# Optimization experiments

Hardware: AMD Instinct MI355X
Metric: run time of the kernel (lower is better)

Reference implementation:

```python
"""Hybrid decoder layer: parallel head groups (Hymba-style) of a causal multi-scale pooling mixer,
an S5 diagonal state-space mixer and a 4-head cross-attention into memory tokens, all fed by one
combined input projection, each branch SiLU-gated (Mamba-style), concatenated into one output
projection, wrapped in sandwich RMSNorm (Gemma-2 style).

Inputs:  x   (BATCH, SEQ, D_MODEL) float32 residual stream
         mem (BATCH, N_MEM, D_MODEL) float32 memory tokens
         per-layer parameters stacked along a leading DEPTH axis
Output:  (BATCH, SEQ, D_MODEL)
"""
import math
import jax, jax.numpy as jnp
from jax import lax

D_MODEL = 1024
BATCH = 32
SEQ = 2048
DEPTH = 1

MIX_W = D_MODEL
POOL_W = (3 * D_MODEL) // 8
SSM_W = (3 * D_MODEL) // 8
ATT_W = D_MODEL - POOL_W - SSM_W
IN_W = 2 * MIX_W
POOL_WINDOWS = (2, 4, 8, 16)
POOL_GROUPS = len(POOL_WINDOWS)
POOL_GW = POOL_W // POOL_GROUPS
SSM_GROUP = 16
SSM_NG = SSM_W // SSM_GROUP
SSM_N = 64
DT_MIN = 1e-3
DT_MAX = 1e-1
N_MEM = 256
MEM_HEADS = 4
MEM_HD = ATT_W // MEM_HEADS
EPS = 1e-6


def rmsnorm(x, g):
    xf = x.astype(jnp.float32)
    xf = xf * lax.rsqrt(jnp.mean(xf * xf, axis=-1, keepdims=True) + EPS)
    return (xf * g.astype(jnp.float32)).astype(x.dtype)


def pool_mixer(u, w_pool, pool_scale):
    """Causal multi-scale average pooling minus identity, per-group linear map, per-channel scale.
    u: (B, L, POOL_W)"""
    b, l, _ = u.shape
    uf = u.astype(jnp.float32)
    cs0 = jnp.concatenate([jnp.zeros((b, 1, POOL_W), jnp.float32), jnp.cumsum(uf, axis=1)], axis=1)
    pos = jnp.arange(1, l + 1, dtype=jnp.float32)[None, :, None]
    outs = []
    for gi, w in enumerate(POOL_WINDOWS):
        sl = slice(gi * POOL_GW, (gi + 1) * POOL_GW)
        c = cs0[..., sl]
        lower = jnp.concatenate([jnp.zeros((b, w - 1, POOL_GW), jnp.float32), c[:, :l - w + 1]], axis=1)
        mean = (c[:, 1:] - lower) / jnp.minimum(pos, float(w))
        outs.append(jnp.einsum('blc,cd->bld', mean - uf[..., sl], w_pool[gi].astype(jnp.float32)))
    y = jnp.concatenate(outs, axis=-1) * pool_scale.astype(jnp.float32)
    return y.astype(u.dtype)


def _ssm_combine(e1, e2):
    a1, b1 = e1
    a2, b2 = e2
    return a1 * a2, a2 * b1 + b2


def s5_mixer(u, a_re, a_im, log_dt, b_re, b_im, c_re, c_im, d_skip, w_glu):
    """S5 complex-diagonal MIMO SSM per channel group, ZOH discretisation, parallel scan, GLU.
    u: (B, L, SSM_W)"""
    bsz, l, _ = u.shape
    f32 = jnp.float32
    uf = u.astype(f32).reshape(bsz, l, SSM_NG, SSM_GROUP)
    lam = lax.complex(a_re.astype(f32), a_im.astype(f32))
    dt = jnp.exp(log_dt.astype(f32))[:, None]
    lam_bar = jnp.exp(lam * dt)
    b_mat = lax.complex(b_re.astype(f32), b_im.astype(f32))
    c_mat = lax.complex(c_re.astype(f32), c_im.astype(f32))
    b_bar = ((lam_bar - 1.0) / lam)[..., None] * b_mat
    bu = jnp.einsum('blgc,gnc->blgn', uf.astype(jnp.complex64), b_bar)
    lam_all = jnp.broadcast_to(lam_bar, bu.shape)
    _, hs = lax.associative_scan(_ssm_combine, (lam_all, bu), axis=1)
    y = jnp.einsum('blgn,gcn->blgc', hs, c_mat).real + d_skip.astype(f32).reshape(SSM_NG, SSM_GROUP) * uf
    y = jax.nn.gelu(y.reshape(bsz, l, SSM_W))
    z = y @ w_glu.astype(f32)
    out = z[..., :SSM_W] * jax.nn.sigmoid(z[..., SSM_W:])
    return out.astype(u.dtype)


def memory_attention(q, mem, g_mem, w_kv):
    """4-head cross-attention from every position into the fixed memory tokens.
    q: (B, L, ATT_W), mem: (B, N_MEM, D_MODEL)"""
    bsz, l, _ = q.shape
    m = rmsnorm(mem, g_mem)
    kv = m @ w_kv
    k = kv[..., :ATT_W].reshape(bsz, -1, MEM_HEADS, MEM_HD).astype(jnp.float32)
    v = kv[..., ATT_W:].reshape(bsz, -1, MEM_HEADS, MEM_HD).astype(jnp.float32)
    qh = q.reshape(bsz, l, MEM_HEADS, MEM_HD).astype(jnp.float32)
    s = jnp.einsum('blhd,bmhd->bhlm', qh, k) * (MEM_HD ** -0.5)
    p = jax.nn.softmax(s, axis=-1)
    o = jnp.einsum('bhlm,bmhd->blhd', p, v).reshape(bsz, l, ATT_W)
    return o.astype(q.dtype)


def setup_inputs(seed: int = 0) -> dict:
    key = jax.random.key(seed)
    ks = jax.random.split(key, 20)
    f32 = jnp.float32
    nrm = lambda k, shape, s: jax.random.normal(k, shape, f32) * s
    n_idx = jnp.arange(SSM_N, dtype=f32)
    a_re = -0.5 + nrm(ks[5], (DEPTH, SSM_NG, SSM_N), 1e-2)
    a_im = math.pi * n_idx[None, None, :] + nrm(ks[6], (DEPTH, SSM_NG, SSM_N), 1e-2)
    log_dt = jax.random.uniform(ks[7], (DEPTH, SSM_NG), f32, math.log(DT_MIN), math.log(DT_MAX))
    return {
        "x": nrm(ks[0], (BATCH, SEQ, D_MODEL), 1.0),
        "mem": nrm(ks[1], (BATCH, N_MEM, D_MODEL), 1.0),
        "g_pre": 1.0 + nrm(ks[2], (DEPTH, D_MODEL), 0.02),
        "w_in": nrm(ks[3], (DEPTH, D_MODEL, IN_W), D_MODEL ** -0.5),
        "w_pool": nrm(ks[4], (DEPTH, POOL_GROUPS, POOL_GW, POOL_GW), POOL_GW ** -0.5),
        "pool_scale": 1.0 + nrm(ks[8], (DEPTH, POOL_W), 0.02),
        "a_re": a_re,
        "a_im": a_im,
        "log_dt": log_dt,
        "b_re": nrm(ks[9], (DEPTH, SSM_NG, SSM_N, SSM_GROUP), (2 * SSM_GROUP) ** -0.5),
        "b_im": nrm(ks[10], (DEPTH, SSM_NG, SSM_N, SSM_GROUP), (2 * SSM_GROUP) ** -0.5),
        "c_re": nrm(ks[11], (DEPTH, SSM_NG, SSM_GROUP, SSM_N), (2 * SSM_N) ** -0.5),
        "c_im": nrm(ks[12], (DEPTH, SSM_NG, SSM_GROUP, SSM_N), (2 * SSM_N) ** -0.5),
        "d_skip": nrm(ks[13], (DEPTH, SSM_W), 1.0),
        "w_glu": nrm(ks[14], (DEPTH, SSM_W, 2 * SSM_W), SSM_W ** -0.5),
        "g_mem": 1.0 + nrm(ks[15], (DEPTH, D_MODEL), 0.02),
        "w_kv": nrm(ks[16], (DEPTH, D_MODEL, 2 * ATT_W), D_MODEL ** -0.5),
        "w_out": nrm(ks[17], (DEPTH, MIX_W, D_MODEL), MIX_W ** -0.5),
        "g_post": 1.0 + nrm(ks[18], (DEPTH, D_MODEL), 0.02),
    }


def reference(x, mem, g_pre, w_in, w_pool, pool_scale, a_re, a_im, log_dt, b_re, b_im,
              c_re, c_im, d_skip, w_glu, g_mem, w_kv, w_out, g_post):
    for i in range(DEPTH):
        h = rmsnorm(x, g_pre[i])
        proj = h @ w_in[i]
        val, gate = proj[..., :MIX_W], proj[..., MIX_W:]
        u_pool = val[..., :POOL_W]
        u_ssm = val[..., POOL_W:POOL_W + SSM_W]
        q = val[..., POOL_W + SSM_W:]
        y_pool = pool_mixer(u_pool, w_pool[i], pool_scale[i])
        y_ssm = s5_mixer(u_ssm, a_re[i], a_im[i], log_dt[i], b_re[i], b_im[i],
                         c_re[i], c_im[i], d_skip[i], w_glu[i])
        y_att = memory_attention(q, mem, g_mem[i], w_kv[i])
        y = jnp.concatenate([y_pool, y_ssm, y_att], axis=-1) * jax.nn.silu(gate)
        out = y @ w_out[i]
        x = x + rmsnorm(out, g_post[i])
    return x
```

## Files before the change

kernel.hip:

```cpp
#include <hip/hip_runtime.h>
#include <hip/hip_cooperative_groups.h>
#include <cstdio>
#include <cstdint>
namespace cg = cooperative_groups;

#ifndef ONE_LAUNCH
#define ONE_LAUNCH 1
#endif

#define LAS __attribute__((address_space(3)))
typedef unsigned short bf16_t;
typedef short bf16x8 __attribute__((ext_vector_type(8)));
typedef float f32x4 __attribute__((ext_vector_type(4)));
typedef unsigned u32x4 __attribute__((ext_vector_type(4)));
typedef unsigned u32x2 __attribute__((ext_vector_type(2)));

constexpr int NB = 32, SEQ = 2048, DM = 1024, NTOK = NB * SEQ;
constexpr int POOLW = 384, SSMW = 384, ATTW = 256, INW = 2048;
constexpr int NG = 24, SN = 64, SG = 16;
constexpr int CT = 32, NCH = SEQ / CT, NRC = NB * NCH;
constexpr int UK = CT * SG;
constexpr int UROW = NG * 640 + 64;
constexpr int NMEM = 256, NH = 4, HD = 64;
constexpr float EPS = 1e-6f;
// ... 214 lines not shown
#pragma unroll
                        for (int j = 0; j < 4; ++j) { p[j * NMEM] = f2bf(v0[j]); p[(4 + j) * NMEM] = f2bf(v1[j]); } }
                }
        }
    }
};
struct EpiS2 {
    static constexpr bool PERM = true;
    bf16_t* YB;
    __device__ __forceinline__ void operator()(const Acc& acc, const Unit& u, int wr, int wc, int fr, int fq) const {
#pragma unroll
        for (int bj = 0; bj < 2; ++bj) {
            const int j0 = u.pn * BM + 128 * bj + 32 * wc + 8 * fq, t = j0 >> 4, cp = j0 & 15;
#pragma unroll
            for (int ai = 0; ai < 2; ++ai)
#pragma unroll
                for (int m = 0; m < 4; ++m) {
                    const int row = u.pm * BM + ai * HALF + wr * 64 + m * 16 + fr;
                    f32x4 v0 = acc[ai][bj][m][0], v1 = acc[ai][bj][m][1];
#pragma unroll
                    for (int j = 0; j < 4; ++j) { v0[j] = gelu_tanh_f(v0[j]); v1[j] = gelu_tanh_f(v1[j]); }
                    *(u32x4*)(YB + ((size_t)row * CT + t) * SSMW + u.aux * SG + cp) = pack8(v0, v1);
                }
        }
    }
};
struct EpiGlu {
    static constexpr bool PERM = true;
    const bf16_t* PROJ; bf16_t* GB;
    __device__ __forceinline__ void operator()(const Acc& acc, const Unit& u, int wr, int wc, int fr, int fq) const {
        const int jj0 = (u.pn * BM + 32 * wc + 8 * fq) >> 1;
        const unsigned row0 = (unsigned)(u.pm * BM + wr * 64 + fr);
        const unsigned goff0 = (row0 * INW + 1024 + 384 + jj0) * 2u, ooff0 = (row0 * DM + 384 + jj0) * 2u;
#pragma unroll
        for (int ai = 0; ai < 2; ++ai)
#pragma unroll
            for (int m = 0; m < 4; ++m) {
                const unsigned goff = goff0 + (unsigned)(ai * HALF + m * 16) * INW * 2u, ooff = ooff0 + (unsigned)(ai * HALF + m * 16) * DM * 2u;
#pragma unroll
                for (int bj = 0; bj < 2; ++bj) {
                    const f32x4 z1 = acc[ai][bj][m][0], z2 = acc[ai][bj][m][1];
                    const u32x2 sg = *(const u32x2*)((const char*)PROJ + (goff + 128u * bj));
                    const float o0 = z1[0] * sigmoid_f(z2[0]) * bf_lo(sg.x), o1 = z1[1] * sigmoid_f(z2[1]) * bf_hi(sg.x);
                    const float o2 = z1[2] * sigmoid_f(z2[2]) * bf_lo(sg.y), o3 = z1[3] * sigmoid_f(z2[3]) * bf_hi(sg.y);
                    u32x2 w; w.x = cvt_pk_bf16(o0, o1); w.y = cvt_pk_bf16(o2, o3);
                    *(u32x2*)((char*)GB + (ooff + 128u * bj)) = w;
                }
                asm volatile("" ::: "memory");
            }
    }
};
struct EpiOut {
    static constexpr bool PERM = true;
    bf16_t* OB; float* SSQ;
    __device__ __forceinline__ void operator()(const Acc& acc, const Unit& u, int wr, int wc, int fr, int fq) const {
#pragma unroll
        for (int ai = 0; ai < 2; ++ai)
#pragma unroll
            for (int m = 0; m < 4; ++m) {
                const int row = u.pm * BM + ai * HALF + wr * 64 + m * 16 + fr;
                float s = 0.f;
#pragma unroll
                for (int bj = 0; bj < 2; ++bj) {
                    const int col0 = u.pn * BM + 128 * bj + 32 * wc + 8 * fq;
                    const f32x4 v0 = acc[ai][bj][m][0], v1 = acc[ai][bj][m][1];
                    s += (v0[0] * v0[0] + v0[1] * v0[1]) + (v0[2] * v0[2] + v0[3] * v0[3]) + (v1[0] * v1[0] + v1[1] * v1[1]) + (v1[2] * v1[2] + v1[3] * v1[3]);
                    *(u32x4*)(OB + (size_t)row * DM + col0) = pack8(v0, v1);
                }
                s += __shfl_xor(s, 16); s += __shfl_xor(s, 32);
                if (fq == 0) SSQ[(size_t)row * 16 + u.pn * 4 + wc] = s;
            }
    }
};
}


#define XB_TMO      128
#define XB_XCNT(j)  (256  + 64 * (j))
#define XB_XSUB(j)  (1280 + 64 * (j))
#define XB_XGEN(j)  (2304 + 64 * (j))
#define XB_TOP      3328
// ... 35 lines not shown
        const unsigned old = xb_add(&bar[XB_XSUB(b.x)], 1u);
        const unsigned gen = old / nloc;
        if (old + 1u == (gen + 1u) * nloc) {
            __builtin_amdgcn_fence(__ATOMIC_RELEASE, "agent");
            asm volatile("s_waitcnt vmcnt(0)" ::: "memory");
            const unsigned og = xb_add(&bar[XB_TOP], 1u);
            const unsigned tg = og / nx;
            if (og + 1u == (tg + 1u) * nx) xb_add(&bar[XB_TOPGEN], 1u);
            else XB_SPIN(xb_ld(&bar[XB_TOPGEN]) == tg, bar);
            __builtin_amdgcn_fence(__ATOMIC_ACQUIRE, "agent");
            xb_add(&bar[XB_XGEN(b.x)], 1u);
            asm volatile("s_waitcnt vmcnt(0)" ::: "memory");
        } else {
            XB_SPIN(xb_ld(&bar[XB_XGEN(b.x)]) == gen, bar);
            __builtin_amdgcn_fence(__ATOMIC_ACQUIRE, "agent");
            asm volatile("s_waitcnt vmcnt(0)" ::: "memory");
        }
    }
    __syncthreads();
}

struct Args {
    const float* x; const float* mem; const float* g_pre; const float* w_in; const float* w_pool; const float* pool_scale;
    const float* a_re; const float* a_im; const float* log_dt; const float* b_re; const float* b_im; const float* c_re; const float* c_im;
    const float* d_skip; const float* w_glu; const float* g_mem; const float* w_kv; const float* w_out; const float* g_post;
    float* out; unsigned char* ws; int ph_lo, ph_hi;
};

__device__ __forceinline__ float wave_sum(float v) {
    v += __shfl_xor(v, 32); v += __shfl_xor(v, 16); v += __shfl_xor(v, 8); v += __shfl_xor(v, 4); v += __shfl_xor(v, 2); v += __shfl_xor(v, 1); return v;
}

__device__ __forceinline__ void rmsnorm_rows(const float* src, const float* g, bf16_t* dst, int nrows, int gwave, int nwaves, int lane) {
    for (int row = 2 * gwave; row < nrows; row += 2 * nwaves) {
        const f32x4* p0 = (const f32x4*)(src + (size_t)row * DM); const f32x4* p1 = p0 + DM / 4;
        f32x4 v0[4], v1[4]; float ss0 = 0.f, ss1 = 0.f;
#pragma unroll
        for (int i = 0; i < 4; ++i) { v0[i] = p0[lane + 64 * i]; v1[i] = p1[lane + 64 * i]; }
#pragma unroll
        for (int i = 0; i < 4; ++i) { ss0 += (v0[i][0] * v0[i][0] + v0[i][1] * v0[i][1]) + (v0[i][2] * v0[i][2] + v0[i][3] * v0[i][3]);
                                      ss1 += (v1[i][0] * v1[i][0] + v1[i][1] * v1[i][1]) + (v1[i][2] * v1[i][2] + v1[i][3] * v1[i][3]); }
        ss0 = wave_sum(ss0); ss1 = wave_sum(ss1);
        const float rs0 = rsqrtf(ss0 * (1.0f / DM) + EPS), rs1 = rsqrtf(ss1 * (1.0f / DM) + EPS);
#pragma unroll
        for (int i = 0; i < 4; ++i) { const f32x4 gv = ((const f32x4*)g)[lane + 64 * i];
            u32x2 w; w.x = cvt_pk_bf16(v0[i][0] * rs0 * gv[0], v0[i][1] * rs0 * gv[1]); w.y = cvt_pk_bf16(v0[i][2] * rs0 * gv[2], v0[i][3] * rs0 * gv[3]);
            *(u32x2*)(dst + (size_t)row * DM + 4 * (lane + 64 * i)) = w;
            w.x = cvt_pk_bf16(v1[i][0] * rs1 * gv[0], v1[i][1] * rs1 * gv[1]); w.y = cvt_pk_bf16(v1[i][2] * rs1 * gv[2], v1[i][3] * rs1 * gv[3]);
            *(u32x2*)(dst + (size_t)(row + 1) * DM + 4 * (lane + 64 * i)) = w; }
    }
}

template <int MODE>
__device__ __forceinline__ void tr_tile(const float* src, int ld_src, int k0, int n0, bf16_t* dst, int ld_dst, LAS float* tile, int tid) {
    __syncthreads();
    for (int e = tid; e < 4096; e += 512) { const int kk = e >> 6, nn = e & 63; tile[kk * 65 + nn] = src[(size_t)(k0 + kk) * ld_src + n0 + nn]; }
    __syncthreads();
    for (int e = tid; e < 4096; e += 512) { const int nn = e >> 6, kk = e & 63; int n = n0 + nn;
        if (MODE == 1) { n = (n < 384) ? (8 * (n >> 2) + (n & 3)) : (8 * ((n - 384) >> 2) + 4 + ((n - 384) & 3)); }
        dst[(size_t)n * ld_dst + k0 + kk] = f2bf(tile[kk * 65 + nn]); }
}

__device__ __forceinline__ void pool_item(unsigned char* ws, int id, int tid) {
    bf16_t* const PROJ = (bf16_t*)(ws + WS_PROJ); bf16_t* const GBUF = (bf16_t*)(ws + WS_HB);
    { const int it = id * 512 + tid;
            const int run = it / 48, cgp = it % 48, b = run >> 7, t0 = (run & 127) * 16, gi = cgp / 12, w = 2 << gi;
            const bf16_t* zb = PROJ + (size_t)b * SEQ * INW + 8 * cgp;
            float S[8];
#pragma unroll
            for (int k = 0; k < 8; ++k) S[k] = 0.f;
            for (int i = 1; i < w; ++i) { const int tt = t0 - i; if (tt >= 0) { const u32x4 v = *(const u32x4*)(zb + (size_t)tt * INW);
                S[0] += bf_lo(v.x); S[1] += bf_hi(v.x); S[2] += bf_lo(v.y); S[3] += bf_hi(v.y); S[4] += bf_lo(v.z); S[5] += bf_hi(v.z); S[6] += bf_lo(v.w); S[7] += bf_hi(v.w); } }
            for (int dt = 0; dt < 16; ++dt) {
                const int t = t0 + dt; const u32x4 v = *(const u32x4*)(zb + (size_t)t * INW);
                float z[8] = {bf_lo(v.x), bf_hi(v.x), bf_lo(v.y), bf_hi(v.y), bf_lo(v.z), bf_hi(v.z), bf_lo(v.w), bf_hi(v.w)};
                const float inv = 1.0f / (float)((t + 1) < w ? (t + 1) : w);
                const u32x4 gv = *(const u32x4*)(PROJ + ((size_t)b * SEQ + t) * INW + 1024 + 8 * cgp);
                const float sg[8] = {bf_lo(gv.x), bf_hi(gv.x), bf_lo(gv.y), bf_hi(gv.y), bf_lo(gv.z), bf_hi(gv.z), bf_lo(gv.w), bf_hi(gv.w)};
                float o[8];
#pragma unroll
                for (int k = 0; k < 8; ++k) { S[k] += z[k]; o[k] = (S[k] * inv - z[k]) * sg[k]; }
                u32x4 wv; wv.x = cvt_pk_bf16(o[0], o[1]); wv.y = cvt_pk_bf16(o[2], o[3]); wv.z = cvt_pk_bf16(o[4], o[5]); wv.w = cvt_pk_bf16(o[6], o[7]);
                *(u32x4*)(GBUF + ((size_t)b * SEQ + t) * DM + 8 * cgp) = wv;
                const int tr = t - w + 1;
                if (tr >= 0) { const u32x4 r = *(const u32x4*)(zb + (size_t)tr * INW);
                    S[0] -= bf_lo(r.x); S[1] -= bf_hi(r.x); S[2] -= bf_lo(r.y); S[3] -= bf_hi(r.y); S[4] -= bf_lo(r.z); S[5] -= bf_hi(r.z); S[6] -= bf_lo(r.w); S[7] -= bf_hi(r.w); }
            }
        }
}
#define QW(k) ((unsigned*)(a.ws + WS_CTL) + 3520 + 64 * (k))

__global__ void __launch_bounds__(512, 2) mega(Args a) {
    extern __shared__ __attribute__((aligned(16))) unsigned char lds_raw[];
    LAS unsigned char* lds = (LAS unsigned char*)lds_raw;
    const int G = gridDim.x, bid = blockIdx.x;
#define TIDS int tid = threadIdx.x; asm volatile("" : "+v"(tid)); const int lane = tid & 63, wave = tid >> 6; (void)lane; (void)wave
#define WSP unsigned char* ws = a.ws; asm volatile("" : "+s"(ws))
#define HB ((bf16_t*)(ws + WS_HB))
#define GBUF ((bf16_t*)(ws + WS_HB))
#define PROJ ((bf16_t*)(ws + WS_PROJ))
#define OBUF ((bf16_t*)(ws + WS_PROJ))
#define UBUF ((bf16_t*)(ws + WS_UBUF))
#define SEND ((float*)(ws + WS_SEND))
#define YBUF ((bf16_t*)(ws + WS_YBUF))
#define SSQ ((float*)(ws + WS_SSQ))
#define MBF ((bf16_t*)(ws + WS_MB))
#define KB ((bf16_t*)(ws + WS_KB))
#define VT ((bf16_t*)(ws + WS_VT))
#define WIN ((bf16_t*)(ws + WS_WIN))
#define WKV ((bf16_t*)(ws + WS_WKV))
#define WGLU ((bf16_t*)(ws + WS_WGLU))
#define WOUT ((bf16_t*)(ws + WS_WOUT))
#define BS1 ((bf16_t*)(ws + WS_BS1))
#define BS2 ((bf16_t*)(ws + WS_BS2))
#define LAMT ((float*)(ws + WS_LAMT))
    const int lo = a.ph_lo, hi = a.ph_hi;
    if (threadIdx.x < 4) ((LAS unsigned*)(lds + 131072))[threadIdx.x] = 0u;
    __syncthreads();
    XcdBarrier gbar; gbar.bar = (unsigned*)(a.ws + WS_CTL); gbar.x = 0; gbar.st = (volatile LAS unsigned*)(lds + 131072);
    if (hi - lo > 1) gbar = xcd_barrier_post((unsigned*)(a.ws + WS_CTL), (volatile LAS unsigned*)(lds + 131072));
    if (hi > 8) cg::this_grid().sync();
#ifndef PH_MASK
#define PH_MASK 0xff
#endif
#ifndef PROBE_MASK
#define PROBE_MASK 0
#endif
#define IN(k) (((PH_MASK >> (k)) & 1) && lo <= (k) && (k) < hi)
#define REPS(k) for (int rep_ = 0; rep_ < (((PROBE_MASK >> (k)) & 1) ? 2 : 1); ++rep_)
#define SEAM(k) do { if (IN(k) && IN((k) + 1)) { xcd_barrier(gbar); } } while (0)

    if (IN(0)) REPS(0) {
        WSP;
        TIDS;
        LAS float* sm = (LAS float*)lds;
        constexpr int N_SSM = NG * CT, N_TRIN = 26 * 16, N_TROUT = 256, N_TRGLU = 72, N_TRKV = 128, N_FOLD = 64;
        constexpr int I1 = N_SSM, I2 = I1 + N_TRIN, I3 = I2 + N_TROUT, I4 = I3 + N_TRGLU, I5 = I4 + N_TRKV, I6 = I5 + N_FOLD;
        for (int item = bid; item < I6; item += G) {
            if (item < I1) {
                const int g = item / CT, j = item % CT;
                LAS float* sBr = sm + 512; LAS float* sBi = sm + 1536; LAS float* sCr = sm + 2560; LAS float* sCi = sm + 3616;
                __syncthreads();
#pragma unroll
                for (int r = 0; r < 2; ++r) { const int idx = tid + 512 * r;
                    sBr[idx] = a.b_re[(size_t)g * 1024 + idx]; sBi[idx] = a.b_im[(size_t)g * 1024 + idx];
                    sCr[(idx >> 6) * 65 + (idx & 63)] = a.c_re[(size_t)g * 1024 + idx]; sCi[(idx >> 6) * 65 + (idx & 63)] = a.c_im[(size_t)g * 1024 + idx]; }
                if (tid < 64) {
                    const int n = tid; const float ar = a.a_re[g * SN + n], ai = a.a_im[g * SN + n], dt = expf(a.log_dt[g]);
                    const float xr = ar * dt, yi = ai * dt;
                    float s0, c0, s1, c1, sy, cy;
                    const float m0 = expf((float)j * xr); sincosf((float)j * yi, &s0, &c0);
                    const float m1 = expf((float)(j + 1) * xr); sincosf((float)(j + 1) * yi, &s1, &c1);
                    const float e1 = expm1f(xr); sincosf(yi, &sy, &cy); const float sh = sinf(0.5f * yi);
                    const float br = e1 * cy - 2.f * sh * sh, bi = (e1 + 1.f) * sy;
                    const float den = 1.f / (ar * ar + ai * ai);
                    const float cr = (br * ar + bi * ai) * den, ci = (bi * ar - br * ai) * den;
                    const float ljr = m0 * c0, lji = m0 * s0;
                    sm[n] = ljr; sm[64 + n] = lji; sm[128 + n] = m1 * c1; sm[192 + n] = m1 * s1;
                    sm[256 + n] = ljr * cr - lji * ci; sm[320 + n] = ljr * ci + lji * cr;
                    if (j == CT - 1) { LAMT[(g * SN + n) * 2] = m1 * c1; LAMT[(g * SN + n) * 2 + 1] = m1 * s1; }
                }
                __syncthreads();
                bf16_t* bs2 = BS2 + (size_t)g * 512 * 640;
                if (tid < 256) {
                    const int cp = tid >> 4, c = tid & 15; float kv = 0.f;
                    for (int n = 0; n < SN; ++n) {
                        const float Br = sBr[n * SG + c], Bi = sBi[n * SG + c];
                        const float Cr = sCr[cp * 65 + n], Ci = sCi[cp * 65 + n];
                        const float lr = sm[256 + n], li = sm[320 + n];
                        const float pr = lr * Br - li * Bi, pi = lr * Bi + li * Br;
// ... 36 lines not shown
                for (int e = tid; e < 64 * 96; e += 512) { const int kk = e / 96, c = e % 96; At[kk * 97 + c] = a.w_in[(size_t)(k0 + kk) * INW + gi * 96 + c]; }
                for (int e = tid; e < 96 * 96; e += 512) Wp[e] = a.w_pool[(size_t)gi * 9216 + e];
                __syncthreads();
                const int kk = tid & 63, d0 = (tid >> 6) * 12;
                float ac[12];
#pragma unroll
                for (int i = 0; i < 12; ++i) ac[i] = 0.f;
                for (int c = 0; c < 96; ++c) { const float av = At[kk * 97 + c];
#pragma unroll
                    for (int i = 0; i < 12; ++i) ac[i] += av * Wp[c * 96 + d0 + i]; }
#pragma unroll
                for (int i = 0; i < 12; ++i) { const int d = gi * 96 + d0 + i; WIN[(size_t)d * DM + k0 + kk] = f2bf(ac[i] * a.pool_scale[d]); }
            }
        }
        for (int idx = bid * 512 + tid; idx < NRC * NG * 16; idx += G * 512) { const int row = idx / (NG * 16), rem = idx % (NG * 16), g = rem >> 4, q = rem & 15;
            *(u32x4*)(UBUF + (size_t)row * UROW + g * 640 + 512 + q * 8) = (u32x4){0u, 0u, 0u, 0u}; }
        rmsnorm_rows(a.mem, a.g_mem, MBF, NB * NMEM, bid * 8 + wave, G * 8, lane);
        rmsnorm_rows(a.x, a.g_pre, HB, NTOK, bid * 8 + wave, G * 8, lane);
    }
    SEAM(0);

    if (IN(1)) REPS(1) {
        WSP;
        pg8::Gemm g{HB, WIN, DM, DM, DM}; pg8::OrderStd S; S.init(NTOK, INW, DM, DM, G, bid);
        pg8::EpiIn E{PROJ, UBUF};
        pg8::gemm_phase<pg8::EpiIn, pg8::OrderStd>(lds, g, S, E);
    }
    SEAM(1);

    if (IN(2)) REPS(2) {
        WSP;
        { pg8::Gemm g{UBUF, BS1, UROW, 1280, 1280}; pg8::OrderS1 S{G, bid}; pg8::EpiS1 E{SEND};
          pg8::gemm_phase<pg8::EpiS1, pg8::OrderS1>(lds, g, S, E); }
        { pg8::Gemm g{MBF, WKV, DM, DM, DM}; pg8::OrderStd S; S.init(NB * NMEM, 512, DM, DM, G, (bid + 160) % G); pg8::EpiKV E{KB, VT};
          pg8::gemm_phase<pg8::EpiKV, pg8::OrderStd>(lds, g, S, E); }
    }
    SEAM(2);

    if (IN(3)) REPS(3) {
        WSP;
        TIDS;
        for (int idx = bid * 512 + tid; idx < NB * NG * SN; idx += G * 512) {
            const int b = idx / (NG * SN), rem = idx % (NG * SN), g = rem >> 6, n = rem & 63;
            const float lr = LAMT[(g * SN + n) * 2], li = LAMT[(g * SN + n) * 2 + 1];
            float hr = 0.f, hi2 = 0.f;
            for (int k = 0; k < NCH; ++k) {
                const size_t row = (size_t)b * NCH + k;
                UBUF[row * UROW + g * 640 + 512 + n] = f2bf(hr); UBUF[row * UROW + g * 640 + 576 + n] = f2bf(hi2);
                const float sr = SEND[row * 3072 + g * 128 + n], si = SEND[row * 3072 + g * 128 + 64 + n];
                const float nr = lr * hr - li * hi2 + sr, ni = lr * hi2 + li * hr + si; hr = nr; hi2 = ni;
            }
        }
    }
    SEAM(3);

    if (IN(4)) REPS(4) {
        WSP;
        { pg8::Gemm g{UBUF, BS2, UROW, 640, 640}; pg8::OrderS2 S{G, bid}; pg8::EpiS2 E{YBUF};
          pg8::gemm_phase<pg8::EpiS2, pg8::OrderS2>(lds, g, S, E); }
        TIDS;
        { volatile LAS int* slot = (volatile LAS int*)(lds + 131072 + 16);
          for (;;) {
              __syncthreads();
              if (tid == 0) { const unsigned v = __hip_atomic_fetch_add(QW(0), 1u, __ATOMIC_RELAXED, __HIP_MEMORY_SCOPE_AGENT); *slot = (v < 384u) ? (int)v : -1; }
              __syncthreads();
              const int id = *slot;
              if (id < 0) break;
              pool_item(a.ws, id, tid);
          } }
    }
    SEAM(4);

    if (IN(5)) REPS(5) {
        WSP;
#ifndef NO_GLU
        { pg8::Gemm g{YBUF, WGLU, SSMW, SSMW, SSMW}; pg8::OrderStd S; S.init(NTOK, 768, SSMW, SSMW, G, bid); pg8::EpiGlu E{PROJ, GBUF};
          pg8::gemm_phase<pg8::EpiGlu, pg8::OrderStd>(lds, g, S, E); }
#endif
#ifndef NO_ATT
        TIDS;
        constexpr int VOFF = 256 * 144;
        const int fr = lane & 15, fq = lane >> 4;
        for (int item = bid; item < NB * 4 * NH; item += G) {
            const int b = item >> 4, rem = item & 15, h = rem & 3, qt = rem >> 2;
            const bf16_t* Kg = KB + (size_t)(b * NH + h) * NMEM * HD; const bf16_t* Vg = VT + (size_t)(b * NH + h) * HD * NMEM;
            __syncthreads();
            for (int e = tid; e < 2048; e += 512) { const int m = e >> 3, dc = e & 7; const u32x4 v = *(const u32x4*)(Kg + m * HD + dc * 8);
                const int slot = (m & ~31) + 16 * ((m >> 2) & 1) + 4 * ((m >> 3) & 3) + (m & 3);
                *(LAS u32x4*)(lds + slot * 144 + dc * 16) = v; }
            for (int e = tid; e < 2048; e += 512) { const int d = e >> 5, mc = e & 31; const u32x4 v = *(const u32x4*)(Vg + d * NMEM + mc * 8);
                *(LAS u32x4*)(lds + VOFF + d * 528 + mc * 16) = v; }
            __syncthreads();
            for (int pass = 0; pass < 4; ++pass) {
            const size_t token = (size_t)b * SEQ + qt * 512 + pass * 128 + wave * 16 + fr;
            bf16x8 qf[2];
#pragma unroll
            for (int kk = 0; kk < 2; ++kk) qf[kk] = *(const bf16x8*)(PROJ + token * INW + 768 + h * HD + 32 * kk + 8 * fq);
            f32x4 s[8][2];
            float mx = -3.0e38f;
#pragma unroll
            for (int blk = 0; blk < 8; ++blk)
#pragma unroll
                for (int sub = 0; sub < 2; ++sub) {
                    f32x4 ac = (f32x4){0.f, 0.f, 0.f, 0.f};
#pragma unroll
                    for (int kk = 0; kk < 2; ++kk) { const bf16x8 af = *(const LAS bf16x8*)(lds + (32 * blk + 16 * sub + fr) * 144 + (32 * kk + 8 * fq) * 2);
                        ac = __builtin_amdgcn_mfma_f32_16x16x32_bf16(af, qf[kk], ac, 0, 0, 0); }
                    s[blk][sub] = ac;
                    mx = fmaxf(mx, fmaxf(fmaxf(ac[0], ac[1]), fmaxf(ac[2], ac[3])));
                }
            mx = fmaxf(mx, __shfl_xor(mx, 16)); mx = fmaxf(mx, __shfl_xor(mx, 32));
            float sum = 0.f; bf16x8 pb[8];
#pragma unroll
            for (int blk = 0; blk < 8; ++blk) {
                f32x4 p0, p1;
#pragma unroll
                for (int j = 0; j < 4; ++j) { p0[j] = __builtin_amdgcn_exp2f(s[blk][0][j] - mx); p1[j] = __builtin_amdgcn_exp2f(s[blk][1][j] - mx); }
                sum += (p0[0] + p0[1]) + (p0[2] + p0[3]) + (p1[0] + p1[1]) + (p1[2] + p1[3]);
                const u32x4 pw = pg8::pack8(p0, p1); pb[blk] = __builtin_bit_cast(bf16x8, pw);
            }
            sum += __shfl_xor(sum, 16); sum += __shfl_xor(sum, 32);
            const float inv = 1.0f / sum;
#pragma unroll
            for (int dt = 0; dt < 4; ++dt) {
                f32x4 o = (f32x4){0.f, 0.f, 0.f, 0.f};
#pragma unroll
                for (int blk = 0; blk < 8; ++blk) { const bf16x8 vf = *(const LAS bf16x8*)(lds + VOFF + (16 * dt + fr) * 528 + (32 * blk + 8 * fq) * 2);
                    o = __builtin_amdgcn_mfma_f32_16x16x32_bf16(vf, pb[blk], o, 0, 0, 0); }
                const int d0 = 16 * dt + 4 * fq;
                const u32x2 sg = *(const u32x2*)(PROJ + token * INW + 1024 + 768 + h * HD + d0);
                u32x2 wv; wv.x = cvt_pk_bf16(o[0] * inv * bf_lo(sg.x), o[1] * inv * bf_hi(sg.x)); wv.y = cvt_pk_bf16(o[2] * inv * bf_lo(sg.y), o[3] * inv * bf_hi(sg.y));
                *(u32x2*)(GBUF + token * DM + 768 + h * HD + d0) = wv;
            }
            }
        }
#endif
    }
    SEAM(5);

    if (IN(6)) REPS(6) {
        WSP;
        pg8::Gemm g{GBUF, WOUT, DM, DM, DM}; pg8::OrderStd S; S.init(NTOK, DM, DM, DM, G, bid); pg8::EpiOut E{OBUF, SSQ};
        pg8::gemm_phase<pg8::EpiOut, pg8::OrderStd>(lds, g, S, E);
    }
    SEAM(6);
#ifdef PROBE_SYNCS
    for (int q_ = 0; q_ < PROBE_SYNCS; ++q_) xcd_barrier(gbar);
#endif

    if (IN(7)) REPS(7) {
        WSP;
        TIDS;
        for (int row = bid * 8 + wave; row < NTOK; row += G * 8) {
            float ss = (lane < 16) ? SSQ[(size_t)row * 16 + lane] : 0.f;
            ss = wave_sum(ss);
            const float rs = rsqrtf(ss * (1.0f / DM) + EPS);
#pragma unroll
            for (int i = 0; i < 4; ++i) { const int c = 4 * (lane + 64 * i);
                const u32x2 ov = *(const u32x2*)(OBUF + (size_t)row * DM + c);
                const f32x4 xv = *(const f32x4*)(a.x + (size_t)row * DM + c); const f32x4 gv = *(const f32x4*)(a.g_post + c);
                f32x4 r; r[0] = xv[0] + bf_lo(ov.x) * rs * gv[0]; r[1] = xv[1] + bf_hi(ov.x) * rs * gv[1]; r[2] = xv[2] + bf_lo(ov.y) * rs * gv[2]; r[3] = xv[3] + bf_hi(ov.y) * rs * gv[3];
                *(f32x4*)(a.out + (size_t)row * DM + c) = r; }
        }
    }
#undef IN
#undef SEAM
}

extern "C" void kernel_launch(void* const* d_in, const int* in_sizes, int n_in, void* d_out, int out_size, void* d_ws, size_t ws_size, hipStream_t stream) {
    static int grid = 0;
    if (grid == 0) {
        if (n_in != 19 || ws_size < WS_END) { fprintf(stderr, "kernel_launch: unexpected inputs (n_in %d, ws %zu < %zu)\n", n_in, ws_size, (size_t)WS_END); grid = -1; return; }
        int dev = 0, cus = 0, per_cu = 0;
        hipGetDevice(&dev); hipDeviceGetAttribute(&cus, hipDeviceAttributeMultiprocessorCount, dev);
        if (hipFuncSetAttribute((const void*)mega, hipFuncAttributeMaxDynamicSharedMemorySize, LDS_BYTES) != hipSuccess) { fprintf(stderr, "kernel_launch: hipFuncSetAttribute failed\n"); grid = -1; return; }
        if (hipOccupancyMaxActiveBlocksPerMultiprocessor(&per_cu, (const void*)mega, 512, LDS_BYTES) != hipSuccess || per_cu < 1) { fprintf(stderr, "kernel_launch: occupancy query says %d\n", per_cu); per_cu = 1; }
        (void)hipGetLastError();
        grid = cus;
    }
    if (grid < 0) return;
    Args a{};
    a.x = (const float*)d_in[0]; a.mem = (const float*)d_in[1]; a.g_pre = (const float*)d_in[2]; a.w_in = (const float*)d_in[3]; a.w_pool = (const float*)d_in[4];
    a.pool_scale = (const float*)d_in[5]; a.a_re = (const float*)d_in[6]; a.a_im = (const float*)d_in[7]; a.log_dt = (const float*)d_in[8]; a.b_re = (const float*)d_in[9];
    a.b_im = (const float*)d_in[10]; a.c_re = (const float*)d_in[11]; a.c_im = (const float*)d_in[12]; a.d_skip = (const float*)d_in[13]; a.w_glu = (const float*)d_in[14];
    a.g_mem = (const float*)d_in[15]; a.w_kv = (const float*)d_in[16]; a.w_out = (const float*)d_in[17]; a.g_post = (const float*)d_in[18];
    a.out = (float*)d_out; a.ws = (unsigned char*)d_ws;
    (void)hipMemsetAsync((char*)d_ws + WS_CTL, 0, CTL_BYTES, stream);
#if ONE_LAUNCH
    a.ph_lo = 0; a.ph_hi = 8;
    void* args[] = {&a};
    hipError_t e = hipLaunchCooperativeKernel((const void*)mega, dim3(grid), dim3(512), args, LDS_BYTES, stream);
    if (e != hipSuccess) fprintf(stderr, "kernel_launch: cooperative launch failed: %s (grid %d)\n", hipGetErrorString(e), grid);
#else
    for (int p = 0; p < 8; ++p) { a.ph_lo = p; a.ph_hi = p + 1; hipLaunchKernelGGL(mega, dim3(grid), dim3(512), LDS_BYTES, stream, a); }
#endif
// ... 2 lines not shown
```

Measured before the change: 976.6 us.

## Prefetch loads across memory-bound phases, restructure pooling, fold chunk-state scan into phase 2

The GLU epilogue now loads all gate values before the arithmetic. The RMSNorm and final residual phases software-pipeline the next rows' loads and use nontemporal loads and stores. The pooling mixer is rebuilt around templated per-window runs of 8 tokens that keep history in registers, with fewer, larger work items. The attention loop preloads q and gate fragments for all passes, and the inter-chunk SSM state scan moves from its own phase into phase 2, dropping one grid-wide barrier. These changes target exposed memory latency and synchronisation cost, at the price of higher register pressure and less parallelism in the moved scan, which now runs on only 96 blocks.

```diff
diff --git a/kernel.hip b/kernel.hip
--- a/kernel.hip
+++ b/kernel.hip
@@ -270,21 +270,28 @@
         const int jj0 = (u.pn * BM + 32 * wc + 8 * fq) >> 1;
         const unsigned row0 = (unsigned)(u.pm * BM + wr * 64 + fr);
         const unsigned goff0 = (row0 * INW + 1024 + 384 + jj0) * 2u, ooff0 = (row0 * DM + 384 + jj0) * 2u;
+        u32x2 sgv[2][4][2];
 #pragma unroll
         for (int ai = 0; ai < 2; ++ai)
 #pragma unroll
+            for (int m = 0; m < 4; ++m)
+#pragma unroll
+                for (int bj = 0; bj < 2; ++bj) sgv[ai][m][bj] = *(const u32x2*)((const char*)PROJ + (goff0 + (unsigned)(ai * HALF + m * 16) * INW * 2u + 128u * bj));
+        asm volatile("" ::: "memory");
+#pragma unroll
+        for (int ai = 0; ai < 2; ++ai)
+#pragma unroll
             for (int m = 0; m < 4; ++m) {
-                const unsigned goff = goff0 + (unsigned)(ai * HALF + m * 16) * INW * 2u, ooff = ooff0 + (unsigned)(ai * HALF + m * 16) * DM * 2u;
+                const unsigned ooff = ooff0 + (unsigned)(ai * HALF + m * 16) * DM * 2u;
 #pragma unroll
                 for (int bj = 0; bj < 2; ++bj) {
                     const f32x4 z1 = acc[ai][bj][m][0], z2 = acc[ai][bj][m][1];
-                    const u32x2 sg = *(const u32x2*)((const char*)PROJ + (goff + 128u * bj));
+                    const u32x2 sg = sgv[ai][m][bj];
                     const float o0 = z1[0] * sigmoid_f(z2[0]) * bf_lo(sg.x), o1 = z1[1] * sigmoid_f(z2[1]) * bf_hi(sg.x);
                     const float o2 = z1[2] * sigmoid_f(z2[2]) * bf_lo(sg.y), o3 = z1[3] * sigmoid_f(z2[3]) * bf_hi(sg.y);
                     u32x2 w; w.x = cvt_pk_bf16(o0, o1); w.y = cvt_pk_bf16(o2, o3);
                     *(u32x2*)((char*)GB + (ooff + 128u * bj)) = w;
                 }
-                asm volatile("" ::: "memory");
             }
     }
 };
@@ -386,22 +393,37 @@
 }
 
 __device__ __forceinline__ void rmsnorm_rows(const float* src, const float* g, bf16_t* dst, int nrows, int gwave, int nwaves, int lane) {
-    for (int row = 2 * gwave; row < nrows; row += 2 * nwaves) {
-        const f32x4* p0 = (const f32x4*)(src + (size_t)row * DM); const f32x4* p1 = p0 + DM / 4;
-        f32x4 v0[4], v1[4]; float ss0 = 0.f, ss1 = 0.f;
-#pragma unroll
-        for (int i = 0; i < 4; ++i) { v0[i] = p0[lane + 64 * i]; v1[i] = p1[lane + 64 * i]; }
+    int row = 2 * gwave;
+    if (row >= nrows) return;
+    f32x4 v0[4], v1[4];
+    { const f32x4* p0 = (const f32x4*)(src + (size_t)row * DM); const f32x4* p1 = p0 + DM / 4;
+#pragma unroll
+      for (int i = 0; i < 4; ++i) { v0[i] = __builtin_nontemporal_load(p0 + lane + 64 * i); v1[i] = __builtin_nontemporal_load(p1 + lane + 64 * i); } }
+    f32x4 gv[4];
+#pragma unroll
+    for (int i = 0; i < 4; ++i) gv[i] = ((const f32x4*)g)[lane + 64 * i];
+    for (;;) {
+        const int nrow = row + 2 * nwaves; const bool more = nrow < nrows;
+        f32x4 n0[4], n1[4];
+        if (more) { const f32x4* p0 = (const f32x4*)(src + (size_t)nrow * DM); const f32x4* p1 = p0 + DM / 4;
+#pragma unroll
+            for (int i = 0; i < 4; ++i) { n0[i] = __builtin_nontemporal_load(p0 + lane + 64 * i); n1[i] = __builtin_nontemporal_load(p1 + lane + 64 * i); } }
+        float ss0 = 0.f, ss1 = 0.f;
 #pragma unroll
         for (int i = 0; i < 4; ++i) { ss0 += (v0[i][0] * v0[i][0] + v0[i][1] * v0[i][1]) + (v0[i][2] * v0[i][2] + v0[i][3] * v0[i][3]);
                                       ss1 += (v1[i][0] * v1[i][0] + v1[i][1] * v1[i][1]) + (v1[i][2] * v1[i][2] + v1[i][3] * v1[i][3]); }
         ss0 = wave_sum(ss0); ss1 = wave_sum(ss1);
         const float rs0 = rsqrtf(ss0 * (1.0f / DM) + EPS), rs1 = rsqrtf(ss1 * (1.0f / DM) + EPS);
 #pragma unroll
-        for (int i = 0; i < 4; ++i) { const f32x4 gv = ((const f32x4*)g)[lane + 64 * i];
-            u32x2 w; w.x = cvt_pk_bf16(v0[i][0] * rs0 * gv[0], v0[i][1] * rs0 * gv[1]); w.y = cvt_pk_bf16(v0[i][2] * rs0 * gv[2], v0[i][3] * rs0 * gv[3]);
+        for (int i = 0; i < 4; ++i) {
+            u32x2 w; w.x = cvt_pk_bf16(v0[i][0] * rs0 * gv[i][0], v0[i][1] * rs0 * gv[i][1]); w.y = cvt_pk_bf16(v0[i][2] * rs0 * gv[i][2], v0[i][3] * rs0 * gv[i][3]);
             *(u32x2*)(dst + (size_t)row * DM + 4 * (lane + 64 * i)) = w;
-            w.x = cvt_pk_bf16(v1[i][0] * rs1 * gv[0], v1[i][1] * rs1 * gv[1]); w.y = cvt_pk_bf16(v1[i][2] * rs1 * gv[2], v1[i][3] * rs1 * gv[3]);
+            w.x = cvt_pk_bf16(v1[i][0] * rs1 * gv[i][0], v1[i][1] * rs1 * gv[i][1]); w.y = cvt_pk_bf16(v1[i][2] * rs1 * gv[i][2], v1[i][3] * rs1 * gv[i][3]);
             *(u32x2*)(dst + (size_t)(row + 1) * DM + 4 * (lane + 64 * i)) = w; }
+        if (!more) break;
+#pragma unroll
+        for (int i = 0; i < 4; ++i) { v0[i] = n0[i]; v1[i] = n1[i]; }
+        row = nrow;
     }
 }
 
@@ -415,32 +437,47 @@
         dst[(size_t)n * ld_dst + k0 + kk] = f2bf(tile[kk * 65 + nn]); }
 }
 
+template <int W>
+__device__ __forceinline__ void pool_run(const bf16_t* PROJ, bf16_t* GBUF, int b, int t0, int cgp) {
+    const bf16_t* zb = PROJ + ((size_t)b * SEQ + t0) * INW + 8 * cgp;
+    bf16_t* ob = GBUF + ((size_t)b * SEQ + t0) * DM + 8 * cgp;
+    u32x4 hist[W - 1], zc[8], gc[8];
+#pragma unroll
+    for (int i = 0; i < W - 1; ++i) hist[i] = (t0 - 1 - i >= 0) ? *(const u32x4*)(zb - (size_t)(i + 1) * INW) : (u32x4){0u, 0u, 0u, 0u};
+#pragma unroll
+    for (int d = 0; d < 8; ++d) { zc[d] = *(const u32x4*)(zb + (size_t)d * INW); gc[d] = *(const u32x4*)(zb + (size_t)d * INW + 1024); }
+    float S[8];
+#pragma unroll
+    for (int q = 0; q < 8; ++q) S[q] = 0.f;
+#pragma unroll
+    for (int i = 0; i < W - 1; ++i) { const u32x4 v = hist[i];
+        S[0] += bf_lo(v.x); S[1] += bf_hi(v.x); S[2] += bf_lo(v.y); S[3] += bf_hi(v.y); S[4] += bf_lo(v.z); S[5] += bf_hi(v.z); S[6] += bf_lo(v.w); S[7] += bf_hi(v.w); }
+#pragma unroll
+    for (int d = 0; d < 8; ++d) {
+        const u32x4 v = zc[d], gv = gc[d];
+        const float z[8] = {bf_lo(v.x), bf_hi(v.x), bf_lo(v.y), bf_hi(v.y), bf_lo(v.z), bf_hi(v.z), bf_lo(v.w), bf_hi(v.w)};
+        const float sg[8] = {bf_lo(gv.x), bf_hi(gv.x), bf_lo(gv.y), bf_hi(gv.y), bf_lo(gv.z), bf_hi(gv.z), bf_lo(gv.w), bf_hi(gv.w)};
+        const int cnt = (t0 + d + 1) < W ? (t0 + d + 1) : W;
+        const float inv = 1.0f / (float)cnt;
+        float o[8];
+#pragma unroll
+        for (int q = 0; q < 8; ++q) { S[q] += z[q]; o[q] = (S[q] * inv - z[q]) * sg[q]; }
+        u32x4 wv; wv.x = cvt_pk_bf16(o[0], o[1]); wv.y = cvt_pk_bf16(o[2], o[3]); wv.z = cvt_pk_bf16(o[4], o[5]); wv.w = cvt_pk_bf16(o[6], o[7]);
+        *(u32x4*)(ob + (size_t)d * DM) = wv;
+        const u32x4 r = (d - W + 1 >= 0) ? zc[(d - W + 1 >= 0) ? (d - W + 1) : 0] : hist[(W - 2 - d >= 0) ? (W - 2 - d) : 0];
+        S[0] -= bf_lo(r.x); S[1] -= bf_hi(r.x); S[2] -= bf_lo(r.y); S[3] -= bf_hi(r.y); S[4] -= bf_lo(r.z); S[5] -= bf_hi(r.z); S[6] -= bf_lo(r.w); S[7] -= bf_hi(r.w);
+    }
+}
 __device__ __forceinline__ void pool_item(unsigned char* ws, int id, int tid) {
-    bf16_t* const PROJ = (bf16_t*)(ws + WS_PROJ); bf16_t* const GBUF = (bf16_t*)(ws + WS_HB);
-    { const int it = id * 512 + tid;
-            const int run = it / 48, cgp = it % 48, b = run >> 7, t0 = (run & 127) * 16, gi = cgp / 12, w = 2 << gi;
-            const bf16_t* zb = PROJ + (size_t)b * SEQ * INW + 8 * cgp;
-            float S[8];
-#pragma unroll
-            for (int k = 0; k < 8; ++k) S[k] = 0.f;
-            for (int i = 1; i < w; ++i) { const int tt = t0 - i; if (tt >= 0) { const u32x4 v = *(const u32x4*)(zb + (size_t)tt * INW);
-                S[0] += bf_lo(v.x); S[1] += bf_hi(v.x); S[2] += bf_lo(v.y); S[3] += bf_hi(v.y); S[4] += bf_lo(v.z); S[5] += bf_hi(v.z); S[6] += bf_lo(v.w); S[7] += bf_hi(v.w); } }
-            for (int dt = 0; dt < 16; ++dt) {
-                const int t = t0 + dt; const u32x4 v = *(const u32x4*)(zb + (size_t)t * INW);
-                float z[8] = {bf_lo(v.x), bf_hi(v.x), bf_lo(v.y), bf_hi(v.y), bf_lo(v.z), bf_hi(v.z), bf_lo(v.w), bf_hi(v.w)};
-                const float inv = 1.0f / (float)((t + 1) < w ? (t + 1) : w);
-                const u32x4 gv = *(const u32x4*)(PROJ + ((size_t)b * SEQ + t) * INW + 1024 + 8 * cgp);
-                const float sg[8] = {bf_lo(gv.x), bf_hi(gv.x), bf_lo(gv.y), bf_hi(gv.y), bf_lo(gv.z), bf_hi(gv.z), bf_lo(gv.w), bf_hi(gv.w)};
-                float o[8];
-#pragma unroll
-                for (int k = 0; k < 8; ++k) { S[k] += z[k]; o[k] = (S[k] * inv - z[k]) * sg[k]; }
-                u32x4 wv; wv.x = cvt_pk_bf16(o[0], o[1]); wv.y = cvt_pk_bf16(o[2], o[3]); wv.z = cvt_pk_bf16(o[4], o[5]); wv.w = cvt_pk_bf16(o[6], o[7]);
-                *(u32x4*)(GBUF + ((size_t)b * SEQ + t) * DM + 8 * cgp) = wv;
-                const int tr = t - w + 1;
-                if (tr >= 0) { const u32x4 r = *(const u32x4*)(zb + (size_t)tr * INW);
-                    S[0] -= bf_lo(r.x); S[1] -= bf_hi(r.x); S[2] -= bf_lo(r.y); S[3] -= bf_hi(r.y); S[4] -= bf_lo(r.z); S[5] -= bf_hi(r.z); S[6] -= bf_lo(r.w); S[7] -= bf_hi(r.w); }
-            }
-        }
+    const bf16_t* PROJ = (const bf16_t*)(ws + WS_PROJ); bf16_t* GBUF = (bf16_t*)(ws + WS_HB);
+    const int b = id >> 2, tbase = (id & 3) * 512;
+    for (int k = 0; k < 6; ++k) {
+        const int j = k * 512 + tid, gi = __builtin_amdgcn_readfirstlane(j / 768), r = j - gi * 768, run = r / 12, cgp = gi * 12 + (r - run * 12), t0 = tbase + run * 8;
+        if (gi == 0) pool_run<2>(PROJ, GBUF, b, t0, cgp);
+        else if (gi == 1) pool_run<4>(PROJ, GBUF, b, t0, cgp);
+        else if (gi == 2) pool_run<8>(PROJ, GBUF, b, t0, cgp);
+        else pool_run<16>(PROJ, GBUF, b, t0, cgp);
+    }
 }
 #define QW(k) ((unsigned*)(a.ws + WS_CTL) + 3520 + 64 * (k))
 
@@ -490,6 +527,9 @@
         LAS float* sm = (LAS float*)lds;
         constexpr int N_SSM = NG * CT, N_TRIN = 26 * 16, N_TROUT = 256, N_TRGLU = 72, N_TRKV = 128, N_FOLD = 64;
         constexpr int I1 = N_SSM, I2 = I1 + N_TRIN, I3 = I2 + N_TROUT, I4 = I3 + N_TRGLU, I5 = I4 + N_TRKV, I6 = I5 + N_FOLD;
+#ifdef PROBE_ITEMS
+        for (int rp_ = 0; rp_ < 2; ++rp_)
+#endif
         for (int item = bid; item < I6; item += G) {
             if (item < I1) {
                 const int g = item / CT, j = item % CT;
@@ -592,27 +632,25 @@
         WSP;
         { pg8::Gemm g{UBUF, BS1, UROW, 1280, 1280}; pg8::OrderS1 S{G, bid}; pg8::EpiS1 E{SEND};
           pg8::gemm_phase<pg8::EpiS1, pg8::OrderS1>(lds, g, S, E); }
+        {
+            TIDS;
+            asm volatile("s_waitcnt vmcnt(0)" ::: "memory"); __syncthreads();
+            for (int L = bid; L < 96; L += G) {
+                const int pm = L / 12, p = L % 12, b = 4 * pm + (tid >> 7), g = 2 * p + ((tid >> 6) & 1), n = tid & 63;
+                const float lr = LAMT[(g * SN + n) * 2], li = LAMT[(g * SN + n) * 2 + 1];
+                float hr = 0.f, hi2 = 0.f;
+                for (int k = 0; k < NCH; ++k) {
+                    const size_t row = (size_t)b * NCH + k;
+                    UBUF[row * UROW + g * 640 + 512 + n] = f2bf(hr); UBUF[row * UROW + g * 640 + 576 + n] = f2bf(hi2);
+                    const float sr = SEND[row * 3072 + g * 128 + n], si = SEND[row * 3072 + g * 128 + 64 + n];
+                    const float nr = lr * hr - li * hi2 + sr, ni = lr * hi2 + li * hr + si; hr = nr; hi2 = ni;
+                }
+            }
+        }
         { pg8::Gemm g{MBF, WKV, DM, DM, DM}; pg8::OrderStd S; S.init(NB * NMEM, 512, DM, DM, G, (bid + 160) % G); pg8::EpiKV E{KB, VT};
           pg8::gemm_phase<pg8::EpiKV, pg8::OrderStd>(lds, g, S, E); }
     }
     SEAM(2);
-
-    if (IN(3)) REPS(3) {
-        WSP;
-        TIDS;
-        for (int idx = bid * 512 + tid; idx < NB * NG * SN; idx += G * 512) {
-            const int b = idx / (NG * SN), rem = idx % (NG * SN), g = rem >> 6, n = rem & 63;
-            const float lr = LAMT[(g * SN + n) * 2], li = LAMT[(g * SN + n) * 2 + 1];
-            float hr = 0.f, hi2 = 0.f;
-            for (int k = 0; k < NCH; ++k) {
-                const size_t row = (size_t)b * NCH + k;
-                UBUF[row * UROW + g * 640 + 512 + n] = f2bf(hr); UBUF[row * UROW + g * 640 + 576 + n] = f2bf(hi2);
-                const float sr = SEND[row * 3072 + g * 128 + n], si = SEND[row * 3072 + g * 128 + 64 + n];
-                const float nr = lr * hr - li * hi2 + sr, ni = lr * hi2 + li * hr + si; hr = nr; hi2 = ni;
-            }
-        }
-    }
-    SEAM(3);
 
     if (IN(4)) REPS(4) {
         WSP;
@@ -622,7 +660,7 @@
         { volatile LAS int* slot = (volatile LAS int*)(lds + 131072 + 16);
           for (;;) {
               __syncthreads();
-              if (tid == 0) { const unsigned v = __hip_atomic_fetch_add(QW(0), 1u, __ATOMIC_RELAXED, __HIP_MEMORY_SCOPE_AGENT); *slot = (v < 384u) ? (int)v : -1; }
+              if (tid == 0) { const unsigned v = __hip_atomic_fetch_add(QW(0), 1u, __ATOMIC_RELAXED, __HIP_MEMORY_SCOPE_AGENT); *slot = (v < 128u) ? (int)v : -1; }
               __syncthreads();
               const int id = *slot;
               if (id < 0) break;
@@ -641,9 +679,21 @@
         TIDS;
         constexpr int VOFF = 256 * 144;
         const int fr = lane & 15, fq = lane >> 4;
+#ifdef PROBE_ATT
+        for (int rp_ = 0; rp_ < 2; ++rp_)
+#endif
         for (int item = bid; item < NB * 4 * NH; item += G) {
             const int b = item >> 4, rem = item & 15, h = rem & 3, qt = rem >> 2;
             const bf16_t* Kg = KB + (size_t)(b * NH + h) * NMEM * HD; const bf16_t* Vg = VT + (size_t)(b * NH + h) * HD * NMEM;
+            const size_t tok0 = (size_t)b * SEQ + qt * 512 + wave * 16 + fr;
+            bf16x8 qall[4][2]; u32x2 gall[4][4];
+#pragma unroll
+            for (int pass = 0; pass < 4; ++pass) {
+#pragma unroll
+                for (int kk = 0; kk < 2; ++kk) qall[pass][kk] = *(const bf16x8*)(PROJ + (tok0 + pass * 128) * INW + 768 + h * HD + 32 * kk + 8 * fq);
+#pragma unroll
+                for (int dt = 0; dt < 4; ++dt) gall[pass][dt] = *(const u32x2*)(PROJ + (tok0 + pass * 128) * INW + 1024 + 768 + h * HD + 16 * dt + 4 * fq);
+            }
             __syncthreads();
             for (int e = tid; e < 2048; e += 512) { const int m = e >> 3, dc = e & 7; const u32x4 v = *(const u32x4*)(Kg + m * HD + dc * 8);
                 const int slot = (m & ~31) + 16 * ((m >> 2) & 1) + 4 * ((m >> 3) & 3) + (m & 3);
@@ -651,11 +701,12 @@
             for (int e = tid; e < 2048; e += 512) { const int d = e >> 5, mc = e & 31; const u32x4 v = *(const u32x4*)(Vg + d * NMEM + mc * 8);
                 *(LAS u32x4*)(lds + VOFF + d * 528 + mc * 16) = v; }
             __syncthreads();
+#pragma unroll
             for (int pass = 0; pass < 4; ++pass) {
-            const size_t token = (size_t)b * SEQ + qt * 512 + pass * 128 + wave * 16 + fr;
+            const size_t token = tok0 + pass * 128;
             bf16x8 qf[2];
 #pragma unroll
-            for (int kk = 0; kk < 2; ++kk) qf[kk] = *(const bf16x8*)(PROJ + token * INW + 768 + h * HD + 32 * kk + 8 * fq);
+            for (int kk = 0; kk < 2; ++kk) qf[kk] = qall[pass][kk];
             f32x4 s[8][2];
             float mx = -3.0e38f;
 #pragma unroll
@@ -688,7 +739,7 @@
                 for (int blk = 0; blk < 8; ++blk) { const bf16x8 vf = *(const LAS bf16x8*)(lds + VOFF + (16 * dt + fr) * 528 + (32 * blk + 8 * fq) * 2);
                     o = __builtin_amdgcn_mfma_f32_16x16x32_bf16(vf, pb[blk], o, 0, 0, 0); }
                 const int d0 = 16 * dt + 4 * fq;
-                const u32x2 sg = *(const u32x2*)(PROJ + token * INW + 1024 + 768 + h * HD + d0);
+                const u32x2 sg = gall[pass][dt];
                 u32x2 wv; wv.x = cvt_pk_bf16(o[0] * inv * bf_lo(sg.x), o[1] * inv * bf_hi(sg.x)); wv.y = cvt_pk_bf16(o[2] * inv * bf_lo(sg.y), o[3] * inv * bf_hi(sg.y));
                 *(u32x2*)(GBUF + token * DM + 768 + h * HD + d0) = wv;
             }
@@ -711,16 +762,43 @@
     if (IN(7)) REPS(7) {
         WSP;
         TIDS;
-        for (int row = bid * 8 + wave; row < NTOK; row += G * 8) {
-            float ss = (lane < 16) ? SSQ[(size_t)row * 16 + lane] : 0.f;
-            ss = wave_sum(ss);
-            const float rs = rsqrtf(ss * (1.0f / DM) + EPS);
-#pragma unroll
-            for (int i = 0; i < 4; ++i) { const int c = 4 * (lane + 64 * i);
-                const u32x2 ov = *(const u32x2*)(OBUF + (size_t)row * DM + c);
-                const f32x4 xv = *(const f32x4*)(a.x + (size_t)row * DM + c); const f32x4 gv = *(const f32x4*)(a.g_post + c);
-                f32x4 r; r[0] = xv[0] + bf_lo(ov.x) * rs * gv[0]; r[1] = xv[1] + bf_hi(ov.x) * rs * gv[1]; r[2] = xv[2] + bf_lo(ov.y) * rs * gv[2]; r[3] = xv[3] + bf_hi(ov.y) * rs * gv[3];
-                *(f32x4*)(a.out + (size_t)row * DM + c) = r; }
+        {
+            const int nw = G * 8; int row = 2 * (bid * 8 + wave);
+            f32x4 gv[4];
+#pragma unroll
+            for (int i = 0; i < 4; ++i) gv[i] = *(const f32x4*)(a.g_post + 4 * (lane + 64 * i));
+            if (row < NTOK) {
+                float sq0 = (lane < 16) ? SSQ[(size_t)row * 16 + lane] : 0.f, sq1 = (lane < 16) ? SSQ[(size_t)(row + 1) * 16 + lane] : 0.f;
+                u32x2 o0[4], o1[4]; f32x4 x0[4], x1[4];
+#pragma unroll
+                for (int i = 0; i < 4; ++i) { const int c = 4 * (lane + 64 * i);
+                    o0[i] = *(const u32x2*)(OBUF + (size_t)row * DM + c); o1[i] = *(const u32x2*)(OBUF + (size_t)(row + 1) * DM + c);
+                    x0[i] = __builtin_nontemporal_load((const f32x4*)(a.x + (size_t)row * DM + c)); x1[i] = __builtin_nontemporal_load((const f32x4*)(a.x + (size_t)(row + 1) * DM + c)); }
+                for (;;) {
+                    const int nrow = row + 2 * nw; const bool more = nrow < NTOK;
+                    float nq0 = 0.f, nq1 = 0.f; u32x2 p0[4], p1[4]; f32x4 y0[4], y1[4];
+                    if (more) {
+                        nq0 = (lane < 16) ? SSQ[(size_t)nrow * 16 + lane] : 0.f; nq1 = (lane < 16) ? SSQ[(size_t)(nrow + 1) * 16 + lane] : 0.f;
+#pragma unroll
+                        for (int i = 0; i < 4; ++i) { const int c = 4 * (lane + 64 * i);
+                            p0[i] = *(const u32x2*)(OBUF + (size_t)nrow * DM + c); p1[i] = *(const u32x2*)(OBUF + (size_t)(nrow + 1) * DM + c);
+                            y0[i] = __builtin_nontemporal_load((const f32x4*)(a.x + (size_t)nrow * DM + c)); y1[i] = __builtin_nontemporal_load((const f32x4*)(a.x + (size_t)(nrow + 1) * DM + c)); }
+                    }
+                    const float rs0 = rsqrtf(wave_sum(sq0) * (1.0f / DM) + EPS), rs1 = rsqrtf(wave_sum(sq1) * (1.0f / DM) + EPS);
+#pragma unroll
+                    for (int i = 0; i < 4; ++i) { const int c = 4 * (lane + 64 * i);
+                        f32x4 r;
+                        r[0] = x0[i][0] + bf_lo(o0[i].x) * rs0 * gv[i][0]; r[1] = x0[i][1] + bf_hi(o0[i].x) * rs0 * gv[i][1]; r[2] = x0[i][2] + bf_lo(o0[i].y) * rs0 * gv[i][2]; r[3] = x0[i][3] + bf_hi(o0[i].y) * rs0 * gv[i][3];
+                        __builtin_nontemporal_store(r, (f32x4*)(a.out + (size_t)row * DM + c));
+                        r[0] = x1[i][0] + bf_lo(o1[i].x) * rs1 * gv[i][0]; r[1] = x1[i][1] + bf_hi(o1[i].x) * rs1 * gv[i][1]; r[2] = x1[i][2] + bf_lo(o1[i].y) * rs1 * gv[i][2]; r[3] = x1[i][3] + bf_hi(o1[i].y) * rs1 * gv[i][3];
+                        __builtin_nontemporal_store(r, (f32x4*)(a.out + (size_t)(row + 1) * DM + c)); }
+                    if (!more) break;
+                    sq0 = nq0; sq1 = nq1;
+#pragma unroll
+                    for (int i = 0; i < 4; ++i) { o0[i] = p0[i]; o1[i] = p1[i]; x0[i] = y0[i]; x1[i] = y1[i]; }
+                    row = nrow;
+                }
+            }
         }
     }
 #undef IN
```

Result: faster. 905.7 us (-7.3%).
